# Kernel tuning notes

Hardware: AMD Instinct MI355X
Metric: run time of the kernel (lower is better)

## Reference

```python
import math
import jax
import jax.numpy as jnp
from jax import lax
import numpy as np

D_MODEL = 1024
BATCH = 4
SEQ = 4096
DEPTH = 2
DEC_BATCH = 128
DEC_SEQ = 1
PAST_LEN = 8192

GDN_HEADS = 4
GDN_DK = 128
GDN_DV = 128
GDN_CHUNK = 64
CONV_W = 4
LRU_WIDTH = 512
LRU_BLOCKS = 8
LRU_BW = LRU_WIDTH // LRU_BLOCKS
LRU_C = 8.0
SWA_HEADS = 16
SWA_KV_HEADS = 4
SWA_HEAD_DIM = 64
SWA_GROUP = SWA_HEADS // SWA_KV_HEADS
WINDOW = 128
REL_BUCKETS = 32
REL_MAX_DIST = 128
PEER_HEADS = 8
PEER_N_KEYS = 128
PEER_N_EXPERTS = PEER_N_KEYS ** 2
PEER_D_QUERY = 256
PEER_D_SUB = PEER_D_QUERY // 2
PEER_TOPK = 16
PEER_BLOCK = 128
DN_ALPHA = (2 * DEPTH) ** 0.25
DN_BETA = (8 * DEPTH) ** -0.25
LN_EPS = 1e-5
N_AB = (DEPTH + 1) // 2
N_C = DEPTH // 2
GDN_QK_W = GDN_HEADS * GDN_DK
GDN_V_W = GDN_HEADS * GDN_DV
GDN_CONV_CH = 2 * GDN_QK_W + GDN_V_W
AB_IN_COLS = GDN_CONV_CH + GDN_V_W + 2 * GDN_HEADS + 2 * LRU_WIDTH
AB_MIX_W = GDN_V_W + LRU_WIDTH
SWA_Q_W = SWA_HEADS * SWA_HEAD_DIM
SWA_KV_W = SWA_KV_HEADS * SWA_HEAD_DIM
C_IN_COLS = SWA_Q_W + 2 * SWA_KV_W


F32 = jnp.float32


def layer_norm(x, g, b):
    xf = x.astype(F32)
    mu = xf.mean(-1, keepdims=True)
    var = jnp.square(xf - mu).mean(-1, keepdims=True)
    return ((xf - mu) * lax.rsqrt(var + LN_EPS) * g + b).astype(x.dtype)


def causal_conv(x, w, buf, bias=None):
    xp = jnp.concatenate([buf.astype(x.dtype), x], axis=1)
    t_len = x.shape[1]
    y = sum(xp[:, i:i + t_len] * w[i] for i in range(CONV_W))
    if bias is not None:
        y = y + bias
    return y, xp[:, -(CONV_W - 1):]


def l2_normalize(x):
    return x * lax.rsqrt(jnp.sum(x * x, axis=-1, keepdims=True) + 1e-6)


def gated_delta_rule(q, k, v, g, beta, s0):
    bsz, t_len, n_h, _ = q.shape
    n_chunks = -(-t_len // GDN_CHUNK)
    pad = n_chunks * GDN_CHUNK - t_len

    def chunks(t):
        t = jnp.pad(t, [(0, 0), (0, pad)] + [(0, 0)] * (t.ndim - 2))
        t = t.reshape((bsz, n_chunks, GDN_CHUNK) + t.shape[2:])
        return jnp.moveaxis(t, 3, 1)

    q, k, v, g, beta = (chunks(t) for t in (q, k, v, g, beta))
    idx = jnp.arange(GDN_CHUNK)
    incl = idx[:, None] >= idx[None, :]
    strict = idx[:, None] > idx[None, :]
    gc = jnp.cumsum(g, axis=-1)
    decay = jnp.exp(jnp.where(incl, gc[..., :, None] - gc[..., None, :], -jnp.inf))
    kb = k * beta[..., None]
    lower = jnp.where(strict, jnp.einsum('bhncd,bhnsd->bhncs', kb, k) * decay, 0.0)
    rhs = jnp.concatenate([v * beta[..., None], kb * jnp.exp(gc)[..., None]], axis=-1)
    sol = lax.linalg.triangular_solve(lower, rhs, left_side=True, lower=True, unit_diagonal=True)
    u, w = sol[..., :GDN_DV], sol[..., GDN_DV:]
    qk = jnp.einsum('bhncd,bhnsd->bhncs', q, k) * decay

    def step(s, inp):
        q_c, k_c, u_c, w_c, gc_c, qk_c = inp
        v_new = u_c - jnp.einsum('bhcd,bhde->bhce', w_c, s)
        o = (jnp.einsum('bhcd,bhde->bhce', q_c * jnp.exp(gc_c)[..., None], s)
             + jnp.einsum('bhcs,bhse->bhce', qk_c, v_new))
        g_last = gc_c[..., -1:]
        s = (s * jnp.exp(g_last)[..., None]
             + jnp.einsum('bhcd,bhce->bhde', k_c * jnp.exp(g_last - gc_c)[..., None], v_new))
        return s, o

    xs = tuple(jnp.moveaxis(t, 2, 0) for t in (q, k, u, w, gc, qk))
    s_last, o = lax.scan(step, s0, xs)
    o = jnp.moveaxis(o, 0, 2).reshape(bsz, n_h, n_chunks * GDN_CHUNK, GDN_DV)[:, :, :t_len]
    return jnp.moveaxis(o, 1, 2), s_last


def _lru_combine(e1, e2):
    return e1[0] * e2[0], e2[0] * e1[1] + e2[1]


def rg_lru(x, h0, w_r, b_r, w_i, b_i, lam):
    bsz, t_len, _ = x.shape
    xf = x.astype(F32)
    xb = xf.reshape(bsz, t_len, LRU_BLOCKS, LRU_BW)
    r = jax.nn.sigmoid(jnp.einsum('btnc,ncd->btnd', xb, w_r).reshape(bsz, t_len, LRU_WIDTH) + b_r)
    i = jax.nn.sigmoid(jnp.einsum('btnc,ncd->btnd', xb, w_i).reshape(bsz, t_len, LRU_WIDTH) + b_i)
    log_a = -LRU_C * r * jax.nn.softplus(-lam.astype(F32))
    a = jnp.exp(log_a)
    b = jnp.sqrt(-jnp.expm1(2.0 * log_a)) * (i * xf)
    b = b.at[:, 0].add(a[:, 0] * h0.astype(F32))
    _, h = lax.associative_scan(_lru_combine, (a, b), axis=1)
    return h, h[:, -1]


def ab_mixer(x, s0, gdn_buf, h0, lru_buf, w_in, gdn_conv_w, gdn_a_log, gdn_dt_bias, gdn_norm_w,
             lru_conv_w, lru_conv_b, lru_w_r, lru_b_r, lru_w_i, lru_b_i, lru_lam, w_out):
    bsz, t_len, _ = x.shape
    proj = x @ w_in
    splits = np.cumsum([GDN_CONV_CH, GDN_V_W, GDN_HEADS, GDN_HEADS, LRU_WIDTH]).tolist()
    qkv, z, a_raw, b_raw, xr, gate = jnp.split(proj, splits, axis=-1)
    qkv, gdn_buf_new = causal_conv(qkv, gdn_conv_w, gdn_buf)
    qkv = jax.nn.silu(qkv).astype(F32)
    q, k, v = jnp.split(qkv, [GDN_QK_W, 2 * GDN_QK_W], axis=-1)
    q = l2_normalize(q.reshape(bsz, t_len, GDN_HEADS, GDN_DK)) * (GDN_DK ** -0.5)
    k = l2_normalize(k.reshape(bsz, t_len, GDN_HEADS, GDN_DK))
    v = v.reshape(bsz, t_len, GDN_HEADS, GDN_DV)
    beta = jax.nn.sigmoid(b_raw.astype(F32))
    g = -jnp.exp(gdn_a_log.astype(F32)) * jax.nn.softplus(a_raw.astype(F32) + gdn_dt_bias)
    o, s_new = gated_delta_rule(q, k, v, g, beta, s0.astype(F32))
    o = o * lax.rsqrt(jnp.mean(o * o, axis=-1, keepdims=True) + 1e-6) * gdn_norm_w
    o = o * jax.nn.silu(z.astype(F32).reshape(bsz, t_len, GDN_HEADS, GDN_DV))
    o_a = o.reshape(bsz, t_len, GDN_V_W).astype(x.dtype)
    xr, lru_buf_new = causal_conv(xr, lru_conv_w, lru_buf, lru_conv_b)
    h, h_last = rg_lru(xr, h0, lru_w_r, lru_b_r, lru_w_i, lru_b_i, lru_lam)
    o_b = (jax.nn.gelu(gate.astype(F32)) * h).astype(x.dtype)
    y = jnp.concatenate([o_a, o_b], axis=-1) @ w_out
    return y, s_new, gdn_buf_new, h_last, lru_buf_new


def t5_bucket(rel):
    n = jnp.maximum(rel, 0)
    exact = REL_BUCKETS // 2
    nf = jnp.maximum(n, 1).astype(F32)
    large = exact + (jnp.log(nf / exact) / math.log(REL_MAX_DIST / exact)
                     * (REL_BUCKETS - exact)).astype(jnp.int32)
    return jnp.where(n < exact, n, jnp.minimum(large, REL_BUCKETS - 1))


def swa_project(x, w_in, b_in):
    bsz, t_len, _ = x.shape
    proj = x @ w_in + b_in
    q, k, v = jnp.split(proj, [SWA_Q_W, SWA_Q_W + SWA_KV_W], axis=-1)
    return (q.reshape(bsz, t_len, SWA_KV_HEADS, SWA_GROUP, SWA_HEAD_DIM),
            k.reshape(bsz, t_len, SWA_KV_HEADS, SWA_HEAD_DIM),
            v.reshape(bsz, t_len, SWA_KV_HEADS, SWA_HEAD_DIM))


def banded_attention(q, k, v, qpos, kpos, rel_bias, sinks):
    n_blk, n_q = qpos.shape
    n_k = kpos.shape[1]
    rel = qpos[:, :, None] - kpos[:, None, :]
    mask = (rel >= 0) & (rel < WINDOW) & (kpos[:, None, :] >= 0)
    bias = rel_bias.astype(F32)[t5_bucket(rel)]
    bias = bias.reshape(n_blk, n_q, n_k, SWA_KV_HEADS, SWA_GROUP).transpose(0, 3, 4, 1, 2)
    logits = (jnp.einsum('bnqhgd,bnkhd->bnhgqk', q.astype(F32), k.astype(F32)) * (SWA_HEAD_DIM ** -0.5)
              + bias[None])
    logits = jnp.where(mask[None, :, None, None], logits, -jnp.inf)
    sink = sinks.astype(F32).reshape(SWA_KV_HEADS, SWA_GROUP)[None, None, :, :, None, None]
    m = jnp.maximum(logits.max(-1, keepdims=True), sink)
    p = jnp.exp(logits - m)
    probs = p / (p.sum(-1, keepdims=True) + jnp.exp(sink - m))
    return jnp.einsum('bnhgqk,bnkhd->bnqhgd', probs, v.astype(F32))


def swa_prompt(x, w_in, b_in, sinks, w_out, b_out, rel_bias):
    bsz, t_len, _ = x.shape
    q, k, v = swa_project(x, w_in, b_in)
    n_blk = t_len // WINDOW

    def key_blocks(t):
        tp = jnp.concatenate([jnp.zeros_like(t[:, :WINDOW]), t], axis=1)
        prev = tp[:, :t_len].reshape((bsz, n_blk, WINDOW) + t.shape[2:])
        cur = tp[:, WINDOW:].reshape((bsz, n_blk, WINDOW) + t.shape[2:])
        return jnp.concatenate([prev, cur], axis=2)

    base = jnp.arange(n_blk)[:, None] * WINDOW
    qpos = base + jnp.arange(WINDOW)[None, :]
    kpos = base - WINDOW + jnp.arange(2 * WINDOW)[None, :]
    qb = q.reshape(bsz, n_blk, WINDOW, SWA_KV_HEADS, SWA_GROUP, SWA_HEAD_DIM)
    o = banded_attention(qb, key_blocks(k), key_blocks(v), qpos, kpos, rel_bias, sinks)
    y = o.reshape(bsz, t_len, SWA_Q_W).astype(x.dtype) @ w_out + b_out
    return y, k[:, -WINDOW:], v[:, -WINDOW:]


def swa_sample(x, k_buf, v_buf, w_in, b_in, sinks, w_out, b_out, rel_bias):
    bsz, t_len, _ = x.shape
    q, k, v = swa_project(x, w_in, b_in)
    wb = k_buf.shape[1]
    kc = jnp.concatenate([k_buf.astype(k.dtype), k], axis=1)
    vc = jnp.concatenate([v_buf.astype(v.dtype), v], axis=1)
    qpos = (PAST_LEN + jnp.arange(t_len))[None, :]
    kpos = (PAST_LEN - wb + jnp.arange(wb + t_len))[None, :]
    o = banded_attention(q[:, None], kc[:, None], vc[:, None], qpos, kpos, rel_bias, sinks)[:, 0]
    y = o.reshape(bsz, t_len, SWA_Q_W).astype(x.dtype) @ w_out + b_out
    return y, kc[:, -wb:], vc[:, -wb:]


def peer(x, w_q, sub_keys, u_tab, v_tab):
    shp = x.shape
    t = x.reshape(-1, D_MODEL)
    n_tok = t.shape[0]
    n_blocks = -(-n_tok // PEER_BLOCK)
    t = jnp.pad(t, ((0, n_blocks * PEER_BLOCK - n_tok), (0, 0)))
# ... rest of the reference not shown
```

## Files before the change

### kernel.hip

```cpp
#include <hip/hip_runtime.h>
#include <hip/hip_cooperative_groups.h>
#include <cstdio>
#include <cstdint>
namespace cg = cooperative_groups;

namespace pg8 {
#define PG8_LAS __attribute__((address_space(3)))
typedef unsigned short bf16_t;
typedef short bf16x8 __attribute__((ext_vector_type(8)));
typedef float f32x4 __attribute__((ext_vector_type(4)));
typedef unsigned u32x4 __attribute__((ext_vector_type(4)));
constexpr int BM = 256, BK = 64, HALF = 128, HTB = HALF * BK * 2  , STAGE_BYTES = 8 * HTB, NXCD = 8, WGM = 8;

__host__ __device__ __forceinline__ int lds_byte(int r, int c) { const int st = (r >> 4) * 2 + (c >> 5), rr = r & 15, cc = c & 31, ob = rr * 64 + cc * 2; return st * 1024 + (ob ^ (((ob >> 9) & 1) << 5)); }
__host__ __device__ __forceinline__ void stage_rc(int b, int& R, int& C) { const int st = b / 1024, sb = b % 1024, swz = sb ^ (((sb >> 9) & 1) << 5); R = (st >> 1) * 16 + swz / 64; C = (st & 1) * 32 + (swz % 64) / 2; }
__host__ __device__ __forceinline__ int perm32(int rho) { const int n = rho >> 4, i = rho & 15; return 8 * (i >> 2) + 4 * n + (i & 3); }

struct Unit { int pm, pn; };
struct Gemm { const bf16_t* A; const bf16_t* Bt; int M, N, K; };

struct StaticOrder {
    int nM, nN, nwg, G, c;
    __host__ __device__ void init(int M, int N, int G_, int c_) { nM = M / BM; nN = N / BM; nwg = nM * nN; G = G_; c = c_; }
    __host__ __device__ bool next(int i, Unit& u) const {
// ... 811 lines not shown
        _Pragma("unroll") for (int g = 0; g < 16; ++g) { d[g] += DPPF(d[g], 0xB1, 0xf); d[g] += DPPF(d[g], 0x4E, 0xf); d[g] += DPPF(d[g], 0x141, 0xf); d[g] *= sx_; } \
        if (c == 0 && (k_) < nit) { float* pd_ = PDx + (size_t)((tg0 + (k_) * tgstep) * 8 + wave) * 128 + e8 * 16; \
            _Pragma("unroll") for (int j = 0; j < 4; ++j) *(f32x4*)(pd_ + j * 4) = (f32x4){d[j * 4 + 0], d[j * 4 + 1], d[j * 4 + 2], d[j * 4 + 3]}; } } while (0)
__device__ __forceinline__ void peer_u_loop(const bf16* __restrict__ XBp, const int* __restrict__ EXPp, const unsigned char* __restrict__ U8x, float* __restrict__ PDx, int x, int tg0, int tgstep, int nit, int wave, int lane) {
    const int e8 = lane >> 3, c = lane & 7;
    const __amdgpu_buffer_rsrc_t ursrc = __builtin_amdgcn_make_buffer_rsrc((void*)U8x, 0, 16384 * 128, 0x00020000);
    v4u ra[16], rb[16], xa[2], xb[2], i0[4], i1[4];
    PUL_IDS(i0, 0);
    PUL_ROWS(ra, xa, i0, 0);
    PUL_IDS(i1, 1);
#pragma unroll 1
    for (int k = 0; k < nit; k += 2) {
        PUL_ROWS(rb, xb, i1, k + 1);
        PUL_IDS(i0, k + 2);
        PUL_COMP(ra, xa, k);
        PUL_ROWS(ra, xa, i0, k + 2);
        PUL_IDS(i1, k + 3);
        PUL_COMP(rb, xb, k + 1);
    }
}
#define PV_LOAD(VB, grp) do { _Pragma("unroll") for (int i_ = 0; i_ < 4; ++i_) { const int e_ = (grp) * 4 + i_; \
        const int id_ = __builtin_amdgcn_readlane(e_ < 64 ? id0 : id1, e_ & 63); \
        VB[i_] = __builtin_amdgcn_raw_buffer_load_b128(vrsrc, voff, (unsigned)id_ * 1024u, 0); } } while (0)
#define PV_COMP(VB, grp) do { _Pragma("unroll") for (int i_ = 0; i_ < 4; ++i_) { const int e_ = (grp) * 4 + i_; \
        const float cf_ = __uint_as_float(__builtin_amdgcn_readlane(__float_as_uint(e_ < 64 ? cf0 : cf1), e_ & 63)); \
        PE_AXPY4(VB[i_].x, 0); PE_AXPY4(VB[i_].y, 1); PE_AXPY4(VB[i_].z, 2); PE_AXPY4(VB[i_].w, 3); } } while (0)
#define PV_COEFS() \
    const int id0 = exr[lane], id1 = exr[64 + lane]; \
    float dot0 = 0.f, dot1 = 0.f; \
    { const int p0 = lane, p1 = 64 + lane;        \
      _Pragma("unroll") for (int x_ = 0; x_ < 8; ++x_) { dot0 += pdt[(size_t)x_ * NT * 128 + p0]; dot1 += pdt[(size_t)x_ * NT * 128 + p1]; } } \
    const float cf0 = gar[lane] * SV[id0] * geluf_(SU[id0] * dot0), cf1 = gar[64 + lane] * SV[id1] * geluf_(SU[id1] * dot1);
__device__ __forceinline__ void peer_v_w(const float* __restrict__ xrow, const int* __restrict__ exr, const float* __restrict__ gar, const float* __restrict__ pdt,
                                         const unsigned char* __restrict__ V, const float* __restrict__ SU, const float* __restrict__ SV,
                                         const float* __restrict__ g, const float* __restrict__ bta, float* __restrict__ orow, bf16* __restrict__ obrow, int lane) {
    const __amdgpu_buffer_rsrc_t vrsrc = __builtin_amdgcn_make_buffer_rsrc((void*)V, 0, 16384 * 1024, 0x00020000);
    const int voff = lane * 16;
    PV_COEFS()
    float acc[16];
#pragma unroll
    for (int i = 0; i < 16; ++i) acc[i] = 0.f;
    v4u va[4], vb[4], vc[4];
    PV_LOAD(va, 0); PV_LOAD(vb, 1);
#pragma unroll 1
    for (int grp = 0; grp < 30; grp += 3) {
        PV_LOAD(vc, grp + 2);
        PV_COMP(va, grp);
        PV_LOAD(va, grp + 3);
        PV_COMP(vb, grp + 1);
        PV_LOAD(vb, grp + 4);
        PV_COMP(vc, grp + 2);
    }
    PV_COMP(va, 30); PV_COMP(vb, 31);
    float xv[16];
#pragma unroll
    for (int j = 0; j < 4; ++j) { const f32x4 t = *(const f32x4*)(xrow + lane * 16 + j * 4); xv[j * 4 + 0] = t.x; xv[j * 4 + 1] = t.y; xv[j * 4 + 2] = t.z; xv[j * 4 + 3] = t.w; }
    float v[16]; float s = 0.f;
#pragma unroll
    for (int i = 0; i < 16; ++i) { v[i] = ALPHA * xv[i] + acc[i]; s += v[i]; }
    const float mean = wave_sum(s) * (1.0f / 1024.0f); float q = 0.f;
#pragma unroll
    for (int i = 0; i < 16; ++i) { v[i] -= mean; q += v[i] * v[i]; }
    const float rs = rsqrtf(wave_sum(q) * (1.0f / 1024.0f) + LN_EPS);
    float o[16];
#pragma unroll
    for (int j = 0; j < 4; ++j) {
        const f32x4 g4 = *(const f32x4*)(g + lane * 16 + j * 4), b4 = *(const f32x4*)(bta + lane * 16 + j * 4);
        o[j * 4 + 0] = v[j * 4 + 0] * rs * g4.x + b4.x; o[j * 4 + 1] = v[j * 4 + 1] * rs * g4.y + b4.y; o[j * 4 + 2] = v[j * 4 + 2] * rs * g4.z + b4.z; o[j * 4 + 3] = v[j * 4 + 3] * rs * g4.w + b4.w;
        *(f32x4*)(orow + lane * 16 + j * 4) = (f32x4){o[j * 4 + 0], o[j * 4 + 1], o[j * 4 + 2], o[j * 4 + 3]};
    }
    if (obrow) {
        v4u w0, w1; w0.x = pk2(o[0], o[1]); w0.y = pk2(o[2], o[3]); w0.z = pk2(o[4], o[5]); w0.w = pk2(o[6], o[7]); w1.x = pk2(o[8], o[9]); w1.y = pk2(o[10], o[11]); w1.z = pk2(o[12], o[13]); w1.w = pk2(o[14], o[15]);
        *(v4u*)(obrow + lane * 16) = w0; *(v4u*)(obrow + lane * 16 + 8) = w1;
    }
}
__device__ __forceinline__ void peer_v_blk(const float* __restrict__ xrow, const int* __restrict__ exr, const float* __restrict__ gar, const float* __restrict__ pdt,
                                           const unsigned char* __restrict__ V, const float* __restrict__ SU, const float* __restrict__ SV,
                                           const float* __restrict__ g, const float* __restrict__ bta, float* __restrict__ orow, bf16* __restrict__ obrow, int lane, int wave, float* smem) {
    const __amdgpu_buffer_rsrc_t vrsrc = __builtin_amdgcn_make_buffer_rsrc((void*)V, 0, 16384 * 1024, 0x00020000);
    const int voff = lane * 16;
    PV_COEFS()
    float acc[16];
#pragma unroll
    for (int i = 0; i < 16; ++i) acc[i] = 0.f;
    v4u va[4], vb[4], vc[4], vd[4];
    PV_LOAD(va, wave * 4); PV_LOAD(vb, wave * 4 + 1); PV_LOAD(vc, wave * 4 + 2); PV_LOAD(vd, wave * 4 + 3);
    PV_COMP(va, wave * 4); PV_COMP(vb, wave * 4 + 1); PV_COMP(vc, wave * 4 + 2); PV_COMP(vd, wave * 4 + 3);
    float* accs = smem;
    float* sred = smem + 8192;
#pragma unroll
    for (int j = 0; j < 4; ++j) *(f32x4*)(accs + wave * 1024 + lane * 16 + j * 4) = (f32x4){acc[j * 4 + 0], acc[j * 4 + 1], acc[j * 4 + 2], acc[j * 4 + 3]};
    __syncthreads();
    const int tid = wave * 64 + lane;
    float v0 = ALPHA * xrow[tid * 2], v1 = ALPHA * xrow[tid * 2 + 1];
#pragma unroll
    for (int w = 0; w < 8; ++w) { v0 += accs[w * 1024 + tid * 2]; v1 += accs[w * 1024 + tid * 2 + 1]; }
    const float s = wave_sum(v0 + v1);
    if (lane == 0) sred[wave] = s;
    __syncthreads();
    float mean = 0.f;
#pragma unroll
    for (int w = 0; w < 8; ++w) mean += sred[w];
    mean *= (1.0f / 1024.0f);
    __syncthreads();
    const float d0 = v0 - mean, d1 = v1 - mean;
    const float q = wave_sum(d0 * d0 + d1 * d1);
    if (lane == 0) sred[wave] = q;
    __syncthreads();
    float var = 0.f;
#pragma unroll
    for (int w = 0; w < 8; ++w) var += sred[w];
    const float rs = rsqrtf(var * (1.0f / 1024.0f) + LN_EPS);
    const float o0 = d0 * rs * g[tid * 2] + bta[tid * 2], o1 = d1 * rs * g[tid * 2 + 1] + bta[tid * 2 + 1];
    *(float2*)(orow + tid * 2) = make_float2(o0, o1);
    if (obrow) *(unsigned*)(obrow + tid * 2) = pk2(o0, o1);
    __syncthreads();
}

__device__ __forceinline__ void peer_xk(const int* __restrict__ exr, float* __restrict__ gar, const float* __restrict__ pdt, const float* __restrict__ SU, const float* __restrict__ SV, int lane) {
    PV_COEFS()
    gar[lane] = cf0; gar[64 + lane] = cf1;
}
__device__ __forceinline__ void peer_v_slice(const int* __restrict__ exr, const float* __restrict__ cfr, const unsigned char* __restrict__ V8x, float* __restrict__ outs  , int lane) {
    const int e8 = lane >> 3, c = lane & 7;
    const __amdgpu_buffer_rsrc_t vrsrc = __builtin_amdgcn_make_buffer_rsrc((void*)V8x, 0, 16384 * 128, 0x00020000);
    v4u wa[8], wb[8]; float cfa[8], cfb[8];
    int ids[16];
#pragma unroll
    for (int j = 0; j < 4; ++j) { const v4u t = *(const v4u*)(exr + e8 * 16 + j * 4); ids[j * 4 + 0] = (int)t.x; ids[j * 4 + 1] = (int)t.y; ids[j * 4 + 2] = (int)t.z; ids[j * 4 + 3] = (int)t.w; }
#pragma unroll
    for (int g = 0; g < 8; ++g) wa[g] = __builtin_amdgcn_raw_buffer_load_b128(vrsrc, ids[g] * 128 + c * 16, 0, 0);
#pragma unroll
    for (int g = 0; g < 8; ++g) wb[g] = __builtin_amdgcn_raw_buffer_load_b128(vrsrc, ids[8 + g] * 128 + c * 16, 0, 0);
#pragma unroll
    for (int j = 0; j < 2; ++j) { const f32x4 t = *(const f32x4*)(cfr + e8 * 16 + j * 4), u = *(const f32x4*)(cfr + e8 * 16 + 8 + j * 4);
        cfa[j * 4 + 0] = t.x; cfa[j * 4 + 1] = t.y; cfa[j * 4 + 2] = t.z; cfa[j * 4 + 3] = t.w; cfb[j * 4 + 0] = u.x; cfb[j * 4 + 1] = u.y; cfb[j * 4 + 2] = u.z; cfb[j * 4 + 3] = u.w; }
    f32x2_t ap[8];
#pragma unroll
    for (int i = 0; i < 8; ++i) ap[i] = (f32x2_t){0.f, 0.f};
#define PVS_AXPY(w_, k_) do { ap[(k_) * 2] = __builtin_elementwise_fma(cf2_, __builtin_amdgcn_cvt_pk_f32_fp8((w_), false), ap[(k_) * 2]); ap[(k_) * 2 + 1] = __builtin_elementwise_fma(cf2_, __builtin_amdgcn_cvt_pk_f32_fp8((w_), true), ap[(k_) * 2 + 1]); } while (0)
#pragma unroll
    for (int g = 0; g < 8; ++g) { const f32x2_t cf2_ = (f32x2_t){cfa[g], cfa[g]}; PVS_AXPY(wa[g].x, 0); PVS_AXPY(wa[g].y, 1); PVS_AXPY(wa[g].z, 2); PVS_AXPY(wa[g].w, 3); }
#pragma unroll
    for (int g = 0; g < 8; ++g) { const f32x2_t cf2_ = (f32x2_t){cfb[g], cfb[g]}; PVS_AXPY(wb[g].x, 0); PVS_AXPY(wb[g].y, 1); PVS_AXPY(wb[g].z, 2); PVS_AXPY(wb[g].w, 3); }
#undef PVS_AXPY
    float acc[16];
#pragma unroll
    for (int i = 0; i < 8; ++i) { acc[2 * i] = ap[i].x; acc[2 * i + 1] = ap[i].y; }
#pragma unroll
    for (int i = 0; i < 16; ++i) { float v = acc[i]; v += DPPF(v, 0x128, 0xf); v += __shfl_xor(v, 16); v += __shfl_xor(v, 32); acc[i] = v; }
    if (e8 == 0) {
#pragma unroll
        for (int j = 0; j < 4; ++j) *(f32x4*)(outs + c * 16 + j * 4) = (f32x4){acc[j * 4 + 0], acc[j * 4 + 1], acc[j * 4 + 2], acc[j * 4 + 3]};
    }
}
__device__ __forceinline__ void peer_xc(const bf16* __restrict__ xrow, const float* __restrict__ srow, const float* __restrict__ g, const float* __restrict__ bta, float* __restrict__ orow, bf16* __restrict__ obrow, bf16* __restrict__ obrow2, int lane) {
    float v[16]; float s = 0.f;
#pragma unroll
    for (int j = 0; j < 4; ++j) { const v2u ab = *(const v2u*)(xrow + lane * 16 + j * 4); const f32x4 b = *(const f32x4*)(srow + lane * 16 + j * 4);
        v[j * 4 + 0] = ALPHA * bflo(ab.x) + b.x; v[j * 4 + 1] = ALPHA * bfhi(ab.x) + b.y; v[j * 4 + 2] = ALPHA * bflo(ab.y) + b.z; v[j * 4 + 3] = ALPHA * bfhi(ab.y) + b.w; }
#pragma unroll
    for (int i = 0; i < 16; ++i) s += v[i];
    const float mean = wave_sum(s) * (1.0f / 1024.0f); float q = 0.f;
#pragma unroll
    for (int i = 0; i < 16; ++i) { v[i] -= mean; q += v[i] * v[i]; }
    const float rs = rsqrtf(wave_sum(q) * (1.0f / 1024.0f) + LN_EPS);
    float o[16];
#pragma unroll
    for (int j = 0; j < 4; ++j) {
        const f32x4 g4 = *(const f32x4*)(g + lane * 16 + j * 4), b4 = *(const f32x4*)(bta + lane * 16 + j * 4);
        o[j * 4 + 0] = v[j * 4 + 0] * rs * g4.x + b4.x; o[j * 4 + 1] = v[j * 4 + 1] * rs * g4.y + b4.y; o[j * 4 + 2] = v[j * 4 + 2] * rs * g4.z + b4.z; o[j * 4 + 3] = v[j * 4 + 3] * rs * g4.w + b4.w;
        if (orow) *(f32x4*)(orow + lane * 16 + j * 4) = (f32x4){o[j * 4 + 0], o[j * 4 + 1], o[j * 4 + 2], o[j * 4 + 3]};
    }
    if (obrow) {
        v4u w0, w1; w0.x = pk2(o[0], o[1]); w0.y = pk2(o[2], o[3]); w0.z = pk2(o[4], o[5]); w0.w = pk2(o[6], o[7]); w1.x = pk2(o[8], o[9]); w1.y = pk2(o[10], o[11]); w1.z = pk2(o[12], o[13]); w1.w = pk2(o[14], o[15]);
        *(v4u*)(obrow + lane * 16) = w0; *(v4u*)(obrow + lane * 16 + 8) = w1;
        if (obrow2) { *(v4u*)(obrow2 + lane * 16) = w0; *(v4u*)(obrow2 + lane * 16 + 8) = w1; }
    }
}

__device__ __forceinline__ int t5_bucket(int n) {
    if (n < 16) return n;
    const int large = 16 + (int)(logf((float)n / 16.0f) / 2.0794415416798357f * 16.0f);
    return large < 31 ? large : 31;
}
__device__ __forceinline__ void swa_attn(const float* __restrict__ PC, const float* __restrict__ cache_k, const float* __restrict__ cache_v,
                                         const float* __restrict__ rel_bias, const float* __restrict__ sinks, bf16* __restrict__ ATT, int bx) {
    const int tid = threadIdx.x, lane = tid & 63, wid = tid >> 6;
    const int gw = bx * 8 + wid;
    const int t = gw >> 4, h = gw & 15, kvh = h >> 2;
    if (t >= NT) return;
    const bool samp = t >= NP; const int sb = t - NP, pos = t % SEQ;
    const float* qrow = PC + (size_t)t * CN + h * 64;
    float lg[2]; bool valid[2];
#pragma unroll
    for (int rr = 0; rr < 2; ++rr) {
        const int r = lane + 64 * rr;
        const float* krow;
        if (!samp) { valid[rr] = (pos - r) >= 0; krow = PC + (size_t)(valid[rr] ? t - r : t) * CN + 1024 + kvh * 64; }
        else { valid[rr] = true; krow = (r == 0) ? PC + (size_t)t * CN + 1024 + kvh * 64 : cache_k + (((size_t)sb * 128 + (128 - r)) * 4 + kvh) * 64; }
        float dot = 0.f;
#pragma unroll
        for (int d4 = 0; d4 < 16; ++d4) {
            const float4 kv = *(const float4*)(krow + d4 * 4);
            const float4 qv = *(const float4*)(qrow + d4 * 4);
            dot += qv.x * kv.x + qv.y * kv.y + qv.z * kv.z + qv.w * kv.w;
        }
        lg[rr] = valid[rr] ? dot * 0.125f + rel_bias[t5_bucket(r) * 16 + h] : -INFINITY;
    }
    const float sink = sinks[h];
    const float m = fmaxf(wave_max(fmaxf(lg[0], lg[1])), sink);
    float p[2];
#pragma unroll
    for (int rr = 0; rr < 2; ++rr) p[rr] = valid[rr] ? expf(lg[rr] - m) : 0.f;
    const float den = wave_sum(p[0] + p[1]) + expf(sink - m);
    const float inv = 1.0f / den;
    float o = 0.f;
#pragma unroll
    for (int rr = 0; rr < 2; ++rr)
        for (int l2 = 0; l2 < 64; ++l2) {
            const int r = l2 + 64 * rr;
            const float pj = __shfl(p[rr], l2);
            if (pj != 0.f) {
                const float* vrow;
                if (!samp) vrow = PC + (size_t)(t - r) * CN + 1280 + kvh * 64;
                else vrow = (r == 0) ? PC + (size_t)t * CN + 1280 + kvh * 64 : cache_v + (((size_t)sb * 128 + (128 - r)) * 4 + kvh) * 64;
                o += pj * vrow[lane];
            }
        }
    ATT[(size_t)t * D + h * 64 + lane] = (bf16)f2bf(o * inv);
}

__device__ __forceinline__ void swa_kv_out(const float* __restrict__ PC, const float* __restrict__ cache_k, const float* __restrict__ cache_v,
                                           float* __restrict__ pk, float* __restrict__ pv, float* __restrict__ sk, float* __restrict__ sv, int vb) {
    const int c = threadIdx.x & 255, row = vb * 2 + (threadIdx.x >> 8);
    if (row < NB * 128) {
        const int b = row >> 7, i = row & 127;
        const float* src = PC + (size_t)(b * SEQ + SEQ - 128 + i) * CN;
        pk[(size_t)row * 256 + c] = src[1024 + c];
        pv[(size_t)row * 256 + c] = src[1280 + c];
    } else {
        const int r2 = row - NB * 128, sb = r2 >> 7, i = r2 & 127;
        if (i < 127) {
            sk[(size_t)r2 * 256 + c] = cache_k[((size_t)sb * 128 + i + 1) * 256 + c];
            sv[(size_t)r2 * 256 + c] = cache_v[((size_t)sb * 128 + i + 1) * 256 + c];
        } else {
            const float* src = PC + (size_t)(NP + sb) * CN;
            sk[(size_t)r2 * 256 + c] = src[1024 + c];
            sv[(size_t)r2 * 256 + c] = src[1280 + c];
        }
    }
}
#define XB_TMO      128
#define XB_XCNT(j)  (256  + 64 * (j))
#define XB_XSUB(j)  (1280 + 64 * (j))
#define XB_XGEN(j)  (2304 + 64 * (j))
#define XB_TOP      3328
#define XB_TOPGEN   3392
#define XCD_BAR_WORDS 3456
#define XB_SPIN_CAP (1u << 18)

__device__ __forceinline__ unsigned xb_ld(unsigned* p)              { return __hip_atomic_load(p, __ATOMIC_RELAXED, __HIP_MEMORY_SCOPE_AGENT); }
__device__ __forceinline__ unsigned xb_add(unsigned* p, unsigned v) { return __hip_atomic_fetch_add(p, v, __ATOMIC_RELAXED, __HIP_MEMORY_SCOPE_AGENT); }
__device__ __forceinline__ unsigned xb_xcc_id() { return (unsigned)__builtin_amdgcn_s_getreg((3 << 11) | 20) & 0xFu; }
#define XB_SPIN(cond, bar) do { unsigned _sp = 0; while (cond) { __builtin_amdgcn_s_sleep(1); \
    if ((++_sp & 255u) == 0u) { if (xb_ld(&(bar)[XB_TMO])) break; if (_sp > XB_SPIN_CAP) { atomicAdd(&(bar)[XB_TMO], 1u); break; } } } } while (0)

struct XcdBarrier {
    unsigned* bar; unsigned x;
    volatile LAS unsigned* st;
};

__device__ __forceinline__ XcdBarrier xcd_barrier_post(unsigned* bar, volatile LAS unsigned* st) {
    XcdBarrier b; b.bar = bar; b.x = xb_xcc_id(); b.st = st;
    if (threadIdx.x == 0) (void)xb_add(&bar[XB_XCNT(b.x)], 1u);
    return b;
}
__device__ __forceinline__ void xcd_barrier_complete(unsigned* bar, unsigned x, unsigned& nloc, unsigned& nx) {
    const unsigned G = gridDim.x * gridDim.y * gridDim.z;
    unsigned sum, cnt, mine, sp = 0u;
    for (;;) {
        sum = 0u; cnt = 0u; mine = 0u;
#pragma unroll
        for (unsigned j = 0; j < 16; ++j) { const unsigned c = xb_ld(&bar[XB_XCNT(j)]); sum += c; cnt += (c > 0u) ? 1u : 0u; mine = (j == x) ? c : mine; }
        if (sum == G) break;
        __builtin_amdgcn_s_sleep(1);
        if ((++sp & 255u) == 0u) { if (xb_ld(&bar[XB_TMO])) break; if (sp > XB_SPIN_CAP) { atomicAdd(&bar[XB_TMO], 1u); break; } }
    }
    nloc = mine > 0u ? mine : 1u; nx = cnt > 0u ? cnt : 1u;
}

__device__ __forceinline__ void xcd_barrier(const XcdBarrier& b) {
    asm volatile("s_waitcnt vmcnt(0)" ::: "memory");
    __syncthreads();
    if (threadIdx.x == 0) {
        unsigned* bar = b.bar;
        __builtin_amdgcn_s_waitcnt(0);
        unsigned nloc = b.st[0], nx = b.st[1];
        if (nloc == 0u) { xcd_barrier_complete(bar, b.x, nloc, nx); b.st[0] = nloc; b.st[1] = nx; }
        const unsigned old = xb_add(&bar[XB_XSUB(b.x)], 1u);
        const unsigned gen = old / nloc;
        if (old + 1u == (gen + 1u) * nloc) {
            __builtin_amdgcn_fence(__ATOMIC_RELEASE, "agent");
            asm volatile("s_waitcnt vmcnt(0)" ::: "memory");
            const unsigned og = xb_add(&bar[XB_TOP], 1u);
            const unsigned tg = og / nx;
// ... 725 lines not shown
    const float* lru_conv_b = ma.in[14];
    const float* lru_w_r = ma.in[15];
    const float* lru_b_r = ma.in[16];
    const float* lru_w_i = ma.in[17];
    const float* lru_b_i = ma.in[18];
    const float* lru_lam = ma.in[19];
    const float* w_out_ab = ma.in[20];
    const float* w_in_c = ma.in[21];
    const float* b_in_c = ma.in[22];
    const float* swa_sinks = ma.in[23];
    const float* w_out_c = ma.in[24];
    const float* b_out_c = ma.in[25];
    const float* rel_bias = ma.in[26];
    const float* ln_mix_g = ma.in[27];
    const float* ln_mix_b = ma.in[28];
    const float* ln_ffn_g = ma.in[29];
    const float* ln_ffn_b = ma.in[30];
    const float* peer_w_q = ma.in[31];
    const float* peer_keys = ma.in[32];
    const float* peer_u = ma.in[33];
    const float* peer_v = ma.in[34];

    float* out = ma.out;
    float* o_y = out;
    float* o_p_gdn = out + (size_t)NT * D;
    float* o_p_gdn_conv = o_p_gdn + 262144;
    float* o_p_lru = o_p_gdn_conv + 18432;
    float* o_p_lru_conv = o_p_lru + 2048;
    float* o_p_k = o_p_lru_conv + 6144;
    float* o_p_v = o_p_k + 131072;
    float* o_s_gdn = o_p_v + 131072;
    float* o_s_gdn_conv = o_s_gdn + 8388608;
    float* o_s_lru = o_s_gdn_conv + 589824;
    float* o_s_lru_conv = o_s_lru + 65536;
    float* o_s_k = o_s_lru_conv + 196608;
    float* o_s_v = o_s_k + 4194304;

    unsigned char* ws = ma.ws;
    bf16* WAB_T = (bf16*)(ws + WS_WAB); bf16* WOUT_T = (bf16*)(ws + WS_WOUT); bf16* WQ0_T = (bf16*)(ws + WS_WQ0); bf16* WQ1_T = (bf16*)(ws + WS_WQ1);
    bf16* WINC_T = (bf16*)(ws + WS_WINC); bf16* WOUTC_T = (bf16*)(ws + WS_WOUTC);
    bf16* ABUF = (bf16*)(ws + WS_ABUF);
    bf16* PROJ = (bf16*)(ws + WS_P); float* Y = (float*)(ws + WS_P); bf16* Qb = (bf16*)(ws + WS_P); bf16* PCb = (bf16*)(ws + WS_P); float* Y1 = (float*)(ws + WS_P);
    unsigned char* TAB8 = ws + WS_T; float* TSC = (float*)(ws + WS_T + (size_t)4 * 16384 * D);
    float* R_Q = (float*)(ws + WS_Q + Q_QKVS) - (size_t)NP * 1536; float* X2 = (float*)(ws + WS_A);
    GdnChunkBufs cbuf; cbuf.W = (bf16*)(ws + WS_Q + Q_W); cbuf.QG = (bf16*)(ws + WS_Q + Q_QG); cbuf.KDT = (bf16*)(ws + WS_Q + Q_KDT); cbuf.UT = (bf16*)(ws + WS_Q + Q_UT); cbuf.QK = (bf16*)(ws + WS_Q + Q_QK); cbuf.EGL = (float*)(ws + WS_Q + Q_EGL);
    bf16* Yb = (bf16*)(ws + WS_P);
    float* OUTS = (float*)(ws + WS_Q);
    float* PD = (float*)(ws + WS_P);
    bf16* KEYSB = (bf16*)(ws + WS_KEYS); bf16* WRT = (bf16*)(ws + WS_WGT); bf16* WIT = WRT + 8 * 64 * 64;
    float* HEND = (float*)(ws + WS_HEND); float* PEND = HEND + 4 * 64 * 512; float* CIN = PEND + 4 * 64 * 512;
    float* R_A = (float*)(ws + WS_A); float* R_B = (float*)(ws + WS_B); float* R_O = (float*)(ws + WS_O);
    bf16* XRES = (bf16*)(ws + WS_X1);
    float* R_G = (float*)(ws + WS_G); float* R_BETA = (float*)(ws + WS_BETA); float* R_GATE = (float*)(ws + WS_GATE); int* R_EXP = (int*)(ws + WS_EXP);

    for (int u = tid; u < (LDS_BYTES - RING_BYTES) / 4; u += NTH) ((unsigned*)(lds + RING_BYTES))[u] = 0u;
    __syncthreads();
    XcdBarrier bar = xcd_barrier_post((unsigned*)(ws + WS_CTL), (volatile LAS unsigned*)((LAS unsigned char*)lds + MISC_OFF) + 8);
#define GRID_BAR() do { xcd_barrier(bar); asm volatile("" : "+v"(tid)); lane = tid & 63; } while (0)
#define PHASE_LOOP(n) for (int vb = b0; vb < (n); vb += nb)
#define PHASE_END __syncthreads()
#define GEMM_PHASE_M(Mrows, EPI, Aptr, Btptr, Nn, ...) do { pg8::Gemm g_{(const pg8::bf16_t*)(Aptr), (const pg8::bf16_t*)(Btptr), (Mrows), (Nn), D}; pg8::StaticOrder S_; S_.init((Mrows), (Nn), nb, b0); \
        pg8::EPI E_{__VA_ARGS__}; pg8::gemm_phase<pg8::EPI, pg8::StaticOrder, true, true>((PG8_LAS unsigned char*)lds, g_, S_, E_); } while (0)
#define GEMM_PHASE(EPI, Aptr, Btptr, Nn, ...) GEMM_PHASE_M(MP, EPI, Aptr, Btptr, Nn, __VA_ARGS__)
#define GEMM_PHASE_SPLIT(Aptr, Btptr, Nn, Optr, biasptr) do { GEMM_PHASE_M(NP, EpiStoreBf16, Aptr, Btptr, Nn, Optr, Nn, biasptr, NP, Nn); \
        for (int p_ = b0; p_ < 8 * ((Nn) / 64); p_ += nb) sample_gemm_piece(Aptr, Btptr, biasptr, Optr, Nn, p_, lds); } while (0)

    {
        float* scr = smem + wave * 4096;
        const int gw = b0 * NWAVES + wave, NGW = nb * NWAVES;
        constexpr int I_AB = 16 * 97, I_OUT = 16 * 32, I_Q = 16 * 64, I_INC = 16 * 48;
        constexpr int NITEMS = I_AB + I_OUT + 2 * I_Q + I_INC + I_OUT;
        for (int it = gw; it < NITEMS; it += NGW) {
            int r = it;
            if (r < I_AB) { p0_transpose_item(w_in_ab, D, ABN, WAB_T, scr, r, lane); continue; } r -= I_AB;
            if (r < I_OUT) { p0_transpose_item(w_out_ab, D, D, WOUT_T, scr, r, lane); continue; } r -= I_OUT;
            if (r < I_Q) { p0_transpose_item(peer_w_q, D, 2048, WQ0_T, scr, r, lane); continue; } r -= I_Q;
            if (r < I_Q) { p0_transpose_item(peer_w_q + (size_t)D * 2048, D, 2048, WQ1_T, scr, r, lane); continue; } r -= I_Q;
            if (r < I_INC) { p0_transpose_item(w_in_c, D, CN, WINC_T, scr, r, lane); continue; } r -= I_INC;
            p0_transpose_item(w_out_c, D, D, WOUTC_T, scr, r, lane);
        }
        for (int it = b0 * NTH + tid; it < 2 * 8 * 64 * 8; it += nb * NTH) {
            const int gsel = it >> 12, nn = (it >> 9) & 7, dd = (it >> 3) & 63, c8 = (it & 7) * 8;
            const float* wsrc = (gsel ? lru_w_i : lru_w_r) + ((size_t)nn * 64 + c8) * 64 + dd;
            v4u o; o.x = pk2(wsrc[0], wsrc[64]); o.y = pk2(wsrc[128], wsrc[192]); o.z = pk2(wsrc[256], wsrc[320]); o.w = pk2(wsrc[384], wsrc[448]);
            *(v4u*)((gsel ? WIT : WRT) + ((size_t)nn * 64 + dd) * 64 + c8) = o;
        }
        for (int m = gw; m < MP + (ABNP - 97 * 32); m += NGW) {
            if (m < MP) row_to_bf16(m < NP ? x_prompt + (size_t)m * D : (m < NT ? x_sample + (size_t)(m - NP) * D : nullptr), ABUF + (size_t)m * D, lane);
            else row_to_bf16(nullptr, WAB_T + (size_t)(97 * 32 + (m - MP)) * D, lane);
        }
    }
    GRID_BAR();
    if (ma.out == nullptr) grid.sync();
    GEMM_PHASE(EpiStoreBf16, ABUF, WAB_T, ABNP, PROJ, ABN, nullptr, NT, ABN);
    GRID_BAR();
    constexpr int NSPLIT = 28, A_LRU = 4 * NSPLIT, A_GDN = 16 * NSPLIT, B_LRU = 4 * (64 - NSPLIT), B_GDN = 16 * (64 - NSPLIT);
    { AbPrepArgs pa;
      pa.PROJ = PROJ; pa.st_gdn_conv = state_gdn_conv; pa.st_lru_conv = state_lru_conv;
      pa.gdn_conv_w = gdn_conv_w; pa.a_log = gdn_a_log; pa.dt_bias = gdn_dt_bias;
      pa.lru_conv_w = lru_conv_w; pa.lru_conv_b = lru_conv_b; pa.w_r = lru_w_r; pa.b_r = lru_b_r; pa.w_i = lru_w_i; pa.b_i = lru_b_i; pa.lam = lru_lam;
      pa.QKV = R_Q; pa.G = R_G; pa.BETA = R_BETA; pa.LA = R_A; pa.LB = R_B;
      pa.p_gdn_conv = o_p_gdn_conv; pa.p_lru_conv = o_p_lru_conv; pa.s_gdn_conv = o_s_gdn_conv; pa.s_lru_conv = o_s_lru_conv;
      for (int v = b0; v < A_LRU + NS + A_GDN; v += nb) {
          if (v < A_LRU) { lru_prep_unit2(PROJ, lru_conv_w, lru_conv_b, WRT, WIT, lru_b_r, lru_b_i, lru_lam, R_B, R_A, HEND, PEND, o_p_lru_conv, (v / NSPLIT) * 64 + (v % NSPLIT), lds); PHASE_END; }
          else if (v < A_LRU + NS) { ab_prep(pa, NP + (v - A_LRU), smem); PHASE_END; }
          else { const int i = v - A_LRU - NS, h_ = i & 3, n_ = (i >> 2) % NSPLIT, b_ = (i >> 2) / NSPLIT;
                 gdn_prep_unit(PROJ, gdn_conv_w, gdn_a_log, gdn_dt_bias, cbuf, o_p_gdn_conv, (b_ * 64 + n_) * 4 + h_, lds); }
      } }
    GRID_BAR();
    f32x4 seqS[2]; int seqcur = 0;
    const int seq_p = (b0 & 7) + 8 * (b0 >> 5), seq_s = (b0 >> 3) & 3;
    if (b0 < 64) gdn_seq<0, NSPLIT>(cbuf, R_O, o_p_gdn, seq_p >> 2, seq_p & 3, seq_s, lds, seqS, seqcur);
    else for (int v = b0 - 64; v < B_LRU + B_GDN; v += nb - 64) {
        if (v < B_LRU) { lru_prep_unit2(PROJ, lru_conv_w, lru_conv_b, WRT, WIT, lru_b_r, lru_b_i, lru_lam, R_B, R_A, HEND, PEND, o_p_lru_conv, (v / (64 - NSPLIT)) * 64 + NSPLIT + (v % (64 - NSPLIT)), lds); PHASE_END; }
        else { const int i = v - B_LRU, h_ = i & 3, n_ = NSPLIT + (i >> 2) % (64 - NSPLIT), b_ = (i >> 2) / (64 - NSPLIT);
               gdn_prep_unit(PROJ, gdn_conv_w, gdn_a_log, gdn_dt_bias, cbuf, o_p_gdn_conv, (b_ * 64 + n_) * 4 + h_, lds); }
    }
    GRID_BAR();
    if (b0 < 64) gdn_seq<NSPLIT, 64>(cbuf, R_O, o_p_gdn, seq_p >> 2, seq_p & 3, seq_s, lds, seqS, seqcur);
    else if (b0 < 68) lru_carry(HEND, PEND, CIN, o_p_lru, b0 - 64);
    else {
        for (int v = b0 - 68; v < 2048 + 128; v += nb - 68) {
            if (v < 2048) gdn_scan(R_Q, R_G, R_BETA, state_gdn, R_O, o_s_gdn, NP, 1, v & 3, (v >> 2) & 3, v >> 4, smem);
            else lru_scan(R_A, R_B, state_lru, o_s_lru, NP, 1, NS, v - 2048);
            PHASE_END;
        }
        const int gw2 = (b0 - 68) * NWAVES + wave, NGW2 = (nb - 68) * NWAVES;
        for (int m = gw2; m < 512; m += NGW2) row_to_bf16(peer_keys + (size_t)m * D, KEYSB + (size_t)m * D, lane);
        for (int m = gw2; m < 4 * 16384; m += NGW2) {
            const int k = m >> 14, r = m & 16383;
            if (k & 1) row_to_fp8_sliced(peer_v + ((size_t)(k >> 1) * 16384 + r) * D, TAB8 + (size_t)k * 16384 * D, r, TSC + m, lane);
            else row_to_i8_sliced(peer_u + ((size_t)(k >> 1) * 16384 + r) * D, TAB8 + (size_t)k * 16384 * D, r, TSC + m, lane);
        }
    }
    GRID_BAR();
    PHASE_LOOP(NT / 8) { ab_mix_w(PROJ, R_O, R_B, R_A, CIN, gdn_norm_w, ABUF, vb * 8 + wave, lane); }
    GRID_BAR();
    GEMM_PHASE_SPLIT(ABUF, WOUT_T, D, Yb, (const float*)nullptr);
    GRID_BAR();
    PHASE_LOOP(NT / 8) { const int t = vb * 8 + wave;
        ln_res_w<false>(t < NP ? x_prompt + (size_t)t * D : x_sample + (size_t)(t - NP) * D, Yb + (size_t)t * D, ln_mix_g, ln_mix_b, ABUF + (size_t)t * D, lane); }
    GRID_BAR();
    GEMM_PHASE_SPLIT(ABUF, WQ0_T, 2048, Qb, (const float*)nullptr);
    GRID_BAR();
    if ((nb & 7) == 0) { peer_topk_stage_keys(KEYSB, b0 & 7, lds); PHASE_LOOP((NT / 64) * 8) { peer_topk4(Qb, R_EXP, R_GATE, vb >> 3, vb & 7, lds); } }
    else PHASE_LOOP((NT / 64) * 8) { peer_topk_stage_keys(KEYSB, vb & 7, lds); peer_topk4(Qb, R_EXP, R_GATE, vb >> 3, vb & 7, lds); }
    GRID_BAR();
    asm volatile("" : "+v"(tid)); lane = tid & 63;
    { const int x = b0 & 7, tg0 = b0 >> 3, tgstep = nb >> 3, nit = (NT / 8 - tg0 + tgstep - 1) / tgstep;
      peer_u_loop(ABUF, R_EXP, TAB8 + (size_t)x * 16384 * 128, PD + (size_t)x * NT * 128, x, tg0, tgstep, nit, wave, lane); }
    GRID_BAR();
    PHASE_LOOP(NT / 8) { const int t = vb * 8 + wave; peer_xk(R_EXP + (size_t)t * 128, R_GATE + (size_t)t * 128, PD + (size_t)t * 128, TSC, TSC + 16384, lane); }
    GRID_BAR();
    for (int tg = b0 >> 3; tg < NT / 8; tg += nb >> 3) { const int t = tg * 8 + wave, x = b0 & 7;
        peer_v_slice(R_EXP + (size_t)t * 128, R_GATE + (size_t)t * 128, TAB8 + (size_t)16384 * D + (size_t)x * 16384 * 128, OUTS + (size_t)t * D + x * 128, lane); }
    GRID_BAR();
    PHASE_LOOP(NT / 8) { const int t = vb * 8 + wave; peer_xc(ABUF + (size_t)t * D, OUTS + (size_t)t * D, ln_ffn_g, ln_ffn_b, nullptr, ABUF + (size_t)t * D, XRES + (size_t)t * D, lane); }
    GRID_BAR();

    GEMM_PHASE(EpiStoreBf16, ABUF, WINC_T, CN, PCb, CN, b_in_c, NT, CN);
    GRID_BAR();
    PHASE_LOOP(1024 + 256 + (NB * 128 + NS * 128) / 2) {
        if (vb < 1024) attn_unit(PCb, rel_bias, swa_sinks, ABUF, vb, lds);
        else if (vb < 1280) swa_attn_sample(PCb, cache_k, cache_v, rel_bias, swa_sinks, ABUF, (vb - 1024) * 8 + wave, lane);
        else swa_kv_out2(PCb, cache_k, cache_v, o_p_k, o_p_v, o_s_k, o_s_v, vb - 1280);
    }
    GRID_BAR();
    GEMM_PHASE_SPLIT(ABUF, WOUTC_T, D, Yb, b_out_c);
    GRID_BAR();
    PHASE_LOOP(NT / 8) { const int t = vb * 8 + wave;
        ln_res_w<true>(XRES + (size_t)t * D, Yb + (size_t)t * D, ln_mix_g + D, ln_mix_b + D, ABUF + (size_t)t * D, lane); }
    GRID_BAR();
    GEMM_PHASE_SPLIT(ABUF, WQ1_T, 2048, Qb, (const float*)nullptr);
    GRID_BAR();
    if ((nb & 7) == 0) { peer_topk_stage_keys(KEYSB + (size_t)8 * 2 * 128 * 128, b0 & 7, lds); PHASE_LOOP((NT / 64) * 8) { peer_topk4(Qb, R_EXP, R_GATE, vb >> 3, vb & 7, lds); } }
    else PHASE_LOOP((NT / 64) * 8) { peer_topk_stage_keys(KEYSB + (size_t)8 * 2 * 128 * 128, vb & 7, lds); peer_topk4(Qb, R_EXP, R_GATE, vb >> 3, vb & 7, lds); }
    GRID_BAR();
    asm volatile("" : "+v"(tid)); lane = tid & 63;
    { const int x = b0 & 7, tg0 = b0 >> 3, tgstep = nb >> 3, nit = (NT / 8 - tg0 + tgstep - 1) / tgstep;
      peer_u_loop(ABUF, R_EXP, TAB8 + (size_t)2 * 16384 * D + (size_t)x * 16384 * 128, PD + (size_t)x * NT * 128, x, tg0, tgstep, nit, wave, lane); }
    GRID_BAR();
    PHASE_LOOP(NT / 8) { const int t = vb * 8 + wave; peer_xk(R_EXP + (size_t)t * 128, R_GATE + (size_t)t * 128, PD + (size_t)t * 128, TSC + 2 * 16384, TSC + 3 * 16384, lane); }
    GRID_BAR();
    for (int tg = b0 >> 3; tg < NT / 8; tg += nb >> 3) { const int t = tg * 8 + wave, x = b0 & 7;
        peer_v_slice(R_EXP + (size_t)t * 128, R_GATE + (size_t)t * 128, TAB8 + (size_t)3 * 16384 * D + (size_t)x * 16384 * 128, OUTS + (size_t)t * D + x * 128, lane); }
    GRID_BAR();
    PHASE_LOOP(NT / 8) { const int t = vb * 8 + wave; peer_xc(ABUF + (size_t)t * D, OUTS + (size_t)t * D, ln_ffn_g + D, ln_ffn_b + D, o_y + (size_t)t * D, nullptr, nullptr, lane); }
}
}

extern "C" void kernel_launch(void* const* d_in, const int* in_sizes, int n_in,
                              void* d_out, int out_size, void* d_ws, size_t ws_size,
                              hipStream_t stream) {
    static int grid_blocks = 0;
    if (!grid_blocks) {
        int dev = 0, cus = 0, per_cu = 0;
        (void)hipGetDevice(&dev);
        (void)hipDeviceGetAttribute(&cus, hipDeviceAttributeMultiprocessorCount, dev);
        if (hipFuncSetAttribute((const void*)fwd_megakernel, hipFuncAttributeMaxDynamicSharedMemorySize, LDS_BYTES) != hipSuccess) { fprintf(stderr, "hipFuncSetAttribute failed\n"); grid_blocks = -1; return; }
        (void)hipOccupancyMaxActiveBlocksPerMultiprocessor(&per_cu, (const void*)fwd_megakernel, NTH, LDS_BYTES);
        if (per_cu < 1) { fprintf(stderr, "occupancy query says %d blocks per CU\n", per_cu); grid_blocks = -1; return; }
        if (cus * per_cu < 256) { fprintf(stderr, "this kernel needs 256 co-resident workgroups (device reports %d CUs x %d)\n", cus, per_cu); grid_blocks = -1; return; }
        grid_blocks = 256;
    }
    if (grid_blocks < 0) return;
    (void)hipMemsetAsync((char*)d_ws + WS_CTL, 0, CTL_ZERO_BYTES, stream);
    MegaArgs ma{};
    for (int i = 0; i < 35; ++i) ma.in[i] = (const float*)d_in[i];
    ma.out = (float*)d_out;
    ma.ws = (unsigned char*)d_ws;
    void* args[] = {&ma};
    hipError_t e = hipLaunchCooperativeKernel((void*)fwd_megakernel, dim3(grid_blocks), dim3(NTH), args, LDS_BYTES, stream);
    if (e != hipSuccess) fprintf(stderr, "cooperative launch failed: %s (grid %d)\n", hipGetErrorString(e), grid_blocks);
}
```

Before: 1.897 ms.

## Software-pipeline PEER value gather with double-buffered rows and transposed reduction

```diff
diff --git a/kernel.hip b/kernel.hip
--- a/kernel.hip
+++ b/kernel.hip
@@ -987,6 +987,40 @@
     if (e8 == 0) {
 #pragma unroll
         for (int j = 0; j < 4; ++j) *(f32x4*)(outs + c * 16 + j * 4) = (f32x4){acc[j * 4 + 0], acc[j * 4 + 1], acc[j * 4 + 2], acc[j * 4 + 3]};
+    }
+}
+#define PVL_IDS(I, k_) do { const int t_ = ((tg0 + ((k_) < nit ? (k_) : nit - 1) * tgstep) * 8 + wave); _Pragma("unroll") for (int j = 0; j < 4; ++j) I[j] = *(const v4u*)(EXPp + (size_t)t_ * 128 + e8 * 16 + j * 4); } while (0)
+#define PVL_ROWS(R, C, I, k_) do { const int t_ = ((tg0 + ((k_) < nit ? (k_) : nit - 1) * tgstep) * 8 + wave); \
+        _Pragma("unroll") for (int j = 0; j < 4; ++j) C[j] = *(const f32x4*)(CFp + (size_t)t_ * 128 + e8 * 16 + j * 4); \
+        _Pragma("unroll") for (int j = 0; j < 4; ++j) { R[j * 4 + 0] = __builtin_amdgcn_raw_buffer_load_b128(vrsrc, (int)I[j].x * 128 + c * 16, 0, 0); R[j * 4 + 1] = __builtin_amdgcn_raw_buffer_load_b128(vrsrc, (int)I[j].y * 128 + c * 16, 0, 0); \
+            R[j * 4 + 2] = __builtin_amdgcn_raw_buffer_load_b128(vrsrc, (int)I[j].z * 128 + c * 16, 0, 0); R[j * 4 + 3] = __builtin_amdgcn_raw_buffer_load_b128(vrsrc, (int)I[j].w * 128 + c * 16, 0, 0); } } while (0)
+#define PVL_AXPY(w_, k2_) do { ap[(k2_) * 2] = __builtin_elementwise_fma(cf2_, __builtin_amdgcn_cvt_pk_f32_fp8((w_), false), ap[(k2_) * 2]); ap[(k2_) * 2 + 1] = __builtin_elementwise_fma(cf2_, __builtin_amdgcn_cvt_pk_f32_fp8((w_), true), ap[(k2_) * 2 + 1]); } while (0)
+#define PVL_COMP(R, C, k_) do { f32x2_t ap[8]; \
+        _Pragma("unroll") for (int i = 0; i < 8; ++i) ap[i] = (f32x2_t){0.f, 0.f}; \
+        _Pragma("unroll") for (int g = 0; g < 16; ++g) { const float cfs_ = C[g >> 2][g & 3]; const f32x2_t cf2_ = (f32x2_t){cfs_, cfs_}; PVL_AXPY(R[g].x, 0); PVL_AXPY(R[g].y, 1); PVL_AXPY(R[g].z, 2); PVL_AXPY(R[g].w, 3); } \
+        float acc[16]; \
+        _Pragma("unroll") for (int i = 0; i < 8; ++i) { acc[2 * i] = ap[i].x; acc[2 * i + 1] = ap[i].y; } \
+        float a8[8], a4[4], a2[2]; \
+        _Pragma("unroll") for (int i = 0; i < 8; ++i) { const float keep = hA ? acc[8 + i] : acc[i], send = hA ? acc[i] : acc[8 + i]; a8[i] = keep + __shfl_xor(send, 32); } \
+        _Pragma("unroll") for (int i = 0; i < 4; ++i) { const float keep = hB ? a8[4 + i] : a8[i], send = hB ? a8[i] : a8[4 + i]; a4[i] = keep + __shfl_xor(send, 16); } \
+        _Pragma("unroll") for (int i = 0; i < 2; ++i) { const float keep = hC ? a4[2 + i] : a4[i], send = hC ? a4[i] : a4[2 + i]; a2[i] = keep + DPPF(send, 0x128, 0xf); } \
+        if ((k_) < nit) *(float2*)(OUTp + (size_t)((tg0 + (k_) * tgstep) * 8 + wave) * D + x * 128 + c * 16 + 2 * e8) = make_float2(a2[0], a2[1]); } while (0)
+__device__ __forceinline__ void peer_v_loop(const int* __restrict__ EXPp, const float* __restrict__ CFp, const unsigned char* __restrict__ V8x, float* __restrict__ OUTp, int x, int tg0, int tgstep, int nit, int wave, int lane) {
+    const int e8 = lane >> 3, c = lane & 7;
+    const bool hA = (lane & 32) != 0, hB = (lane & 16) != 0, hC = (lane & 8) != 0;
+    const __amdgpu_buffer_rsrc_t vrsrc = __builtin_amdgcn_make_buffer_rsrc((void*)V8x, 0, 16384 * 128, 0x00020000);
+    v4u ra[16], rb[16], i0[4], i1[4]; f32x4 ca[4], cb[4];
+    PVL_IDS(i0, 0);
+    PVL_ROWS(ra, ca, i0, 0);
+    PVL_IDS(i1, 1);
+#pragma unroll 1
+    for (int k = 0; k < nit; k += 2) {
+        PVL_ROWS(rb, cb, i1, k + 1);
+        PVL_IDS(i0, k + 2);
+        PVL_COMP(ra, ca, k);
+        PVL_ROWS(ra, ca, i0, k + 2);
+        PVL_IDS(i1, k + 3);
+        PVL_COMP(rb, cb, k + 1);
     }
 }
 __device__ __forceinline__ void peer_xc(const bf16* __restrict__ xrow, const float* __restrict__ srow, const float* __restrict__ g, const float* __restrict__ bta, float* __restrict__ orow, bf16* __restrict__ obrow, bf16* __restrict__ obrow2, int lane) {
@@ -2018,8 +2052,8 @@
     GRID_BAR();
     PHASE_LOOP(NT / 8) { const int t = vb * 8 + wave; peer_xk(R_EXP + (size_t)t * 128, R_GATE + (size_t)t * 128, PD + (size_t)t * 128, TSC, TSC + 16384, lane); }
     GRID_BAR();
-    for (int tg = b0 >> 3; tg < NT / 8; tg += nb >> 3) { const int t = tg * 8 + wave, x = b0 & 7;
-        peer_v_slice(R_EXP + (size_t)t * 128, R_GATE + (size_t)t * 128, TAB8 + (size_t)16384 * D + (size_t)x * 16384 * 128, OUTS + (size_t)t * D + x * 128, lane); }
+    { const int x = b0 & 7, tg0 = b0 >> 3, tgstep = nb >> 3, nit = (NT / 8 - tg0 + tgstep - 1) / tgstep;
+      peer_v_loop(R_EXP, R_GATE, TAB8 + (size_t)16384 * D + (size_t)x * 16384 * 128, OUTS, x, tg0, tgstep, nit, wave, lane); }
     GRID_BAR();
     PHASE_LOOP(NT / 8) { const int t = vb * 8 + wave; peer_xc(ABUF + (size_t)t * D, OUTS + (size_t)t * D, ln_ffn_g, ln_ffn_b, nullptr, ABUF + (size_t)t * D, XRES + (size_t)t * D, lane); }
     GRID_BAR();
@@ -2048,8 +2082,8 @@
     GRID_BAR();
     PHASE_LOOP(NT / 8) { const int t = vb * 8 + wave; peer_xk(R_EXP + (size_t)t * 128, R_GATE + (size_t)t * 128, PD + (size_t)t * 128, TSC + 2 * 16384, TSC + 3 * 16384, lane); }
     GRID_BAR();
-    for (int tg = b0 >> 3; tg < NT / 8; tg += nb >> 3) { const int t = tg * 8 + wave, x = b0 & 7;
-        peer_v_slice(R_EXP + (size_t)t * 128, R_GATE + (size_t)t * 128, TAB8 + (size_t)3 * 16384 * D + (size_t)x * 16384 * 128, OUTS + (size_t)t * D + x * 128, lane); }
+    { const int x = b0 & 7, tg0 = b0 >> 3, tgstep = nb >> 3, nit = (NT / 8 - tg0 + tgstep - 1) / tgstep;
+      peer_v_loop(R_EXP, R_GATE, TAB8 + (size_t)3 * 16384 * D + (size_t)x * 16384 * 128, OUTS, x, tg0, tgstep, nit, wave, lane); }
     GRID_BAR();
     PHASE_LOOP(NT / 8) { const int t = vb * 8 + wave; peer_xc(ABUF + (size_t)t * D, OUTS + (size_t)t * D, ln_ffn_g + D, ln_ffn_b + D, o_y + (size_t)t * D, nullptr, nullptr, lane); }
 }
```

After: 1.882 ms. About the same (-0.8%).
